# Kernel tuning notes

Hardware: AMD Instinct MI355X
Metric: run time of the kernel (lower is better)

The kernel has to match this reference:

```python
import math
import jax, jax.numpy as jnp
from jax import lax
import numpy as np

D_MODEL = 1024
BATCH = 16
SEQ = 2048
DEPTH = 1

A_HEADS = 8
A_HEAD_DIM = 64
IDX_HEADS = 8
IDX_DIM = 64
TOPK_MAX = 256
Q_BLOCK = 128
ROPE_THETA = 10000.0
B_HEADS = 4
B_KEY_DIM = 128
B_VAL_DIM = 128
CONV_WIDTH = 4
CHUNK = 64
D_FF = 2816
MACARON_WEIGHT = 0.5
DEEPNORM_ALPHA = (2.0 * DEPTH) ** 0.25
DEEPNORM_BETA = (8.0 * DEPTH) ** -0.25
LN_EPS = 1e-5
RMS_EPS = 1e-6
N_MOD = 9

MIX_WIDTH = A_HEADS * A_HEAD_DIM + B_HEADS * B_VAL_DIM
IN_SPLITS = (A_HEADS * A_HEAD_DIM, A_HEAD_DIM, A_HEAD_DIM,
             IDX_HEADS * IDX_DIM, IDX_DIM, IDX_HEADS,
             B_HEADS * B_KEY_DIM, B_HEADS * B_KEY_DIM, B_HEADS * B_VAL_DIM,
             B_HEADS * B_VAL_DIM, B_HEADS, B_HEADS)
IN_WIDTH = sum(IN_SPLITS)
CONV_CH = 2 * B_HEADS * B_KEY_DIM + B_HEADS * B_VAL_DIM


def layer_norm(x, g, b):
    xf = x.astype(jnp.float32)
    mu = jnp.mean(xf, axis=-1, keepdims=True)
    var = jnp.mean(jnp.square(xf - mu), axis=-1, keepdims=True)
    return ((xf - mu) * lax.rsqrt(var + LN_EPS) * g + b).astype(x.dtype)


def rms_norm(x, g):
    xf = x.astype(jnp.float32)
    return xf * lax.rsqrt(jnp.mean(jnp.square(xf), axis=-1, keepdims=True) + RMS_EPS) * g


def l2norm(t):
    tf = t.astype(jnp.float32)
    return tf * lax.rsqrt(jnp.sum(jnp.square(tf), axis=-1, keepdims=True) + RMS_EPS)


def modulate(x, shift, scale):
    return x * (1.0 + scale) + shift


def swiglu_ffn(u, w1, w3, w2):
    return (jax.nn.silu(u @ w1) * (u @ w3)) @ w2


def rope(t, positions):
    d = t.shape[-1]
    inv_freq = ROPE_THETA ** (-jnp.arange(0, d, 2, dtype=jnp.float32) / d)
    ang = positions.astype(jnp.float32)[..., None] * inv_freq
    cos = jnp.cos(ang)[:, :, None, :]
    sin = jnp.sin(ang)[:, :, None, :]
    tf = t.astype(jnp.float32)
    t1, t2 = tf[..., : d // 2], tf[..., d // 2:]
    return jnp.concatenate([t1 * cos - t2 * sin, t2 * cos + t1 * sin], axis=-1).astype(t.dtype)


def dsa_sparse_attention(q, k, v, q_idx, k_idx, w_idx):
    bsz, seq = q.shape[0], q.shape[1]
    n_sel = min(TOPK_MAX, seq // 4)
    nblk = seq // Q_BLOCK
    key_pos = jnp.arange(seq)
    b_idx = jnp.arange(bsz)[:, None, None]

    def to_blocks(t):
        return jnp.moveaxis(t.reshape((bsz, nblk, Q_BLOCK) + t.shape[2:]), 1, 0)

    def block(args):
        blk, qb, qib, wib = args
        q_pos = blk * Q_BLOCK + jnp.arange(Q_BLOCK)
        causal = key_pos[None, :] <= q_pos[:, None]
        rel = jax.nn.relu(jnp.einsum('bqhd,bsd->bqhs', qib, k_idx))
        score = jnp.einsum('bqh,bqhs->bqs', wib, rel).astype(jnp.float32)
        score = jnp.where(causal[None], score, -jnp.inf)
        _, sel = lax.top_k(score, n_sel)
        valid = sel <= q_pos[None, :, None]
        k_sel = k[b_idx, sel]
        v_sel = v[b_idx, sel]
        logits = jnp.einsum('bqhd,bqnd->bqhn', qb, k_sel).astype(jnp.float32) * (A_HEAD_DIM ** -0.5)
        logits = jnp.where(valid[:, :, None, :], logits, -jnp.inf)
        p = jax.nn.softmax(logits, axis=-1).astype(v.dtype)
        return jnp.einsum('bqhn,bqnd->bqhd', p, v_sel)

    out = lax.map(block, (jnp.arange(nblk), to_blocks(q), to_blocks(q_idx), to_blocks(w_idx)))
    return jnp.moveaxis(out, 0, 1).reshape(bsz, seq, A_HEADS * A_HEAD_DIM)


def causal_short_conv(u, w):
    n_ch = u.shape[-1]
    return lax.conv_general_dilated(u, w[:, None, :].astype(u.dtype), window_strides=(1,),
                                    padding=[(CONV_WIDTH - 1, 0)],
                                    dimension_numbers=('NWC', 'WIO', 'NWC'),
                                    feature_group_count=n_ch)


def gated_delta_rule_chunked(q, k, v, log_a, beta):
    bsz, seq, nh, dk = q.shape
    dv = v.shape[-1]
    nc = seq // CHUNK

    def chunks(t):
        t = t.astype(jnp.float32).reshape((bsz, nc, CHUNK, nh) + t.shape[3:])
        return jnp.moveaxis(t, 3, 1)

    q, k, v, log_a, beta = (chunks(t) for t in (q, k, v, log_a, beta))
    q = q * (dk ** -0.5)
    gam = jnp.cumsum(log_a, axis=-1)
    diff = gam[..., :, None] - gam[..., None, :]
    strict = jnp.tril(jnp.ones((CHUNK, CHUNK), dtype=bool), -1)
    incl = jnp.tril(jnp.ones((CHUNK, CHUNK), dtype=bool))
    dec_strict = jnp.where(strict, jnp.exp(jnp.where(strict, diff, 0.0)), 0.0)
    dec_incl = jnp.where(incl, jnp.exp(jnp.where(incl, diff, 0.0)), 0.0)
    g_cum = jnp.exp(gam)
    lower = beta[..., :, None] * jnp.einsum('bhnid,bhnjd->bhnij', k, k) * dec_strict
    t_mat = lower + jnp.eye(CHUNK, dtype=jnp.float32)
    w = lax.linalg.triangular_solve(t_mat, (beta * g_cum)[..., None] * k,
                                    left_side=True, lower=True, unit_diagonal=True)
    u = lax.linalg.triangular_solve(t_mat, beta[..., None] * v,
                                    left_side=True, lower=True, unit_diagonal=True)
    a_qk = jnp.einsum('bhnid,bhnjd->bhnij', q, k) * dec_incl
    q_dec = q * g_cum[..., None]
    k_dec = k * jnp.exp(gam[..., -1:] - gam)[..., None]
    g_last = g_cum[..., -1]

    def step(state, xs):
        w_c, u_c, aqk_c, qd_c, kd_c, gl_c = xs
        delta = u_c - w_c @ state
        out = qd_c @ state + aqk_c @ delta
        state = gl_c[..., None, None] * state + jnp.swapaxes(kd_c, -1, -2) @ delta
        return state, out

    xs = tuple(jnp.moveaxis(t, 2, 0) for t in (w, u, a_qk, q_dec, k_dec, g_last))
    state0 = jnp.zeros((bsz, nh, dk, dv), jnp.float32)
    _, out = lax.scan(step, state0, xs)
    out = jnp.moveaxis(out, 0, 2)
    return jnp.moveaxis(out, 1, 3).reshape(bsz, seq, nh, dv)


def hybrid_mixer(u, positions, w_in, conv_w, a_log, dt_bias, dn_norm_g, w_out):
    bsz, seq, _ = u.shape
    split_points = tuple(int(s) for s in np.cumsum(IN_SPLITS)[:-1])
    proj = u @ w_in
    a_q, a_k, a_v, i_q, i_k, i_w, b_q, b_k, b_v, b_z, b_a, b_b = jnp.split(proj, split_points, axis=-1)

    q = rope(a_q.reshape(bsz, seq, A_HEADS, A_HEAD_DIM), positions)
    k = rope(a_k[:, :, None, :], positions)[:, :, 0]
    qi = rope(i_q.reshape(bsz, seq, IDX_HEADS, IDX_DIM), positions)
    ki = rope(i_k[:, :, None, :], positions)[:, :, 0]
    wi = i_w * (IDX_HEADS ** -0.5 * IDX_DIM ** -0.5)
    attn_out = dsa_sparse_attention(q, k, a_v, qi, ki, wi)

    qkv = jax.nn.silu(causal_short_conv(jnp.concatenate([b_q, b_k, b_v], axis=-1), conv_w))
    dq, dk_, dv_ = jnp.split(qkv, (B_HEADS * B_KEY_DIM, 2 * B_HEADS * B_KEY_DIM), axis=-1)
    dq = l2norm(dq.reshape(bsz, seq, B_HEADS, B_KEY_DIM))
    dk_ = l2norm(dk_.reshape(bsz, seq, B_HEADS, B_KEY_DIM))
    dv_ = dv_.reshape(bsz, seq, B_HEADS, B_VAL_DIM)
    log_a = -jnp.exp(a_log.astype(jnp.float32)) * jax.nn.softplus((b_a + dt_bias).astype(jnp.float32))
    beta = jax.nn.sigmoid(b_b.astype(jnp.float32))
    dn = gated_delta_rule_chunked(dq, dk_, dv_, log_a, beta)
    gate = jax.nn.silu(b_z.reshape(bsz, seq, B_HEADS, B_VAL_DIM).astype(jnp.float32))
    dn_out = (rms_norm(dn, dn_norm_g) * gate).astype(u.dtype).reshape(bsz, seq, B_HEADS * B_VAL_DIM)

    return jnp.concatenate([attn_out, dn_out], axis=-1) @ w_out


def setup_inputs(seed: int = 0) -> dict:
    key = jax.random.key(seed)
    ks = jax.random.split(key, 24)
    D = D_MODEL

    def nrm(k, shape, scale):
        return jax.random.normal(k, shape, jnp.float32) * scale

    x = nrm(ks[0], (BATCH, SEQ, D), 1.0)
    c = nrm(ks[1], (BATCH, D), 1.0)
    positions = (jnp.arange(SEQ, dtype=jnp.int32)[None, :]
                 + jax.random.randint(ks[2], (BATCH, 1), 0, 64, dtype=jnp.int32))
    w_ada = nrm(ks[3], (DEPTH, D, N_MOD * D), 0.5 * D ** -0.5)
    b_ada = nrm(ks[4], (DEPTH, N_MOD * D), 0.02)
    ffn1_w1 = nrm(ks[5], (DEPTH, D, D_FF), D ** -0.5)
    ffn1_w3 = nrm(ks[6], (DEPTH, D, D_FF), D ** -0.5)
    ffn1_w2 = nrm(ks[7], (DEPTH, D_FF, D), DEEPNORM_BETA * D_FF ** -0.5)
    ln1_g = 1.0 + nrm(ks[8], (DEPTH, D), 0.02)
    ln1_b = nrm(ks[9], (DEPTH, D), 0.02)
    w_in = nrm(ks[10], (DEPTH, D, IN_WIDTH), D ** -0.5)
    conv_w = nrm(ks[11], (DEPTH, CONV_WIDTH, CONV_CH), CONV_WIDTH ** -0.5)
    a_log = jnp.log(jax.random.uniform(ks[12], (DEPTH, B_HEADS), jnp.float32, 1.0, 16.0))
    dt = jnp.exp(jax.random.uniform(ks[13], (DEPTH, B_HEADS), jnp.float32,
                                    math.log(1e-3), math.log(1e-1)))
    dt_bias = dt + jnp.log(-jnp.expm1(-dt))
    dn_norm_g = 1.0 + nrm(ks[14], (DEPTH, B_VAL_DIM), 0.02)
    w_out = nrm(ks[15], (DEPTH, MIX_WIDTH, D), DEEPNORM_BETA * MIX_WIDTH ** -0.5)
    ln2_g = 1.0 + nrm(ks[16], (DEPTH, D), 0.02)
    ln2_b = nrm(ks[17], (DEPTH, D), 0.02)
    ffn2_w1 = nrm(ks[18], (DEPTH, D, D_FF), D ** -0.5)
    ffn2_w3 = nrm(ks[19], (DEPTH, D, D_FF), D ** -0.5)
    ffn2_w2 = nrm(ks[20], (DEPTH, D_FF, D), DEEPNORM_BETA * D_FF ** -0.5)
    ln3_g = 1.0 + nrm(ks[21], (DEPTH, D), 0.02)
    ln3_b = nrm(ks[22], (DEPTH, D), 0.02)
    return {'x': x, 'c': c, 'positions': positions, 'w_ada': w_ada, 'b_ada': b_ada,
            'ffn1_w1': ffn1_w1, 'ffn1_w3': ffn1_w3, 'ffn1_w2': ffn1_w2, 'ln1_g': ln1_g, 'ln1_b': ln1_b,
            'w_in': w_in, 'conv_w': conv_w, 'a_log': a_log, 'dt_bias': dt_bias, 'dn_norm_g': dn_norm_g,
            'w_out': w_out, 'ln2_g': ln2_g, 'ln2_b': ln2_b,
            'ffn2_w1': ffn2_w1, 'ffn2_w3': ffn2_w3, 'ffn2_w2': ffn2_w2, 'ln3_g': ln3_g, 'ln3_b': ln3_b}


def reference(x, c, positions, w_ada, b_ada, ffn1_w1, ffn1_w3, ffn1_w2, ln1_g, ln1_b,
              w_in, conv_w, a_log, dt_bias, dn_norm_g, w_out, ln2_g, ln2_b,
              ffn2_w1, ffn2_w3, ffn2_w2, ln3_g, ln3_b):
    for layer in range(DEPTH):
        mod = (jax.nn.silu(c) @ w_ada[layer] + b_ada[layer])[:, None, :]
        sh1, sc1, g1, sh2, sc2, g2, sh3, sc3, g3 = jnp.split(mod, N_MOD, axis=-1)
        h = swiglu_ffn(modulate(x, sh1, sc1), ffn1_w1[layer], ffn1_w3[layer], ffn1_w2[layer])
        x = layer_norm(DEEPNORM_ALPHA * x + MACARON_WEIGHT * g1 * h, ln1_g[layer], ln1_b[layer])
        h = hybrid_mixer(modulate(x, sh2, sc2), positions, w_in[layer], conv_w[layer], a_log[layer],
                         dt_bias[layer], dn_norm_g[layer], w_out[layer])
        x = layer_norm(DEEPNORM_ALPHA * x + g2 * h, ln2_g[layer], ln2_b[layer])
        h = swiglu_ffn(modulate(x, sh3, sc3), ffn2_w1[layer], ffn2_w3[layer], ffn2_w2[layer])
        x = layer_norm(DEEPNORM_ALPHA * x + MACARON_WEIGHT * g3 * h, ln3_g[layer], ln3_b[layer])
    return x
```

## Files before the change

kernel.hip:

```cpp
#define MIXER 1
#define BARSEL 0
#define DUP 0
#include <hip/hip_runtime.h>
#include <hip/hip_cooperative_groups.h>
#include <cstdio>
#include <cstdint>
namespace pg8 {
#define PG8_LAS __attribute__((address_space(3)))
typedef unsigned short bf16_t;
typedef short bf16x8 __attribute__((ext_vector_type(8)));
typedef float f32x4 __attribute__((ext_vector_type(4)));
typedef unsigned u32x4 __attribute__((ext_vector_type(4)));
constexpr int BM = 256, BK = 64, HALF = 128, HTB = HALF * BK * 2  , STAGE_BYTES = 8 * HTB, NXCD = 8, WGM = 8;

__host__ __device__ __forceinline__ int lds_byte(int r, int c) { const int st = (r >> 4) * 2 + (c >> 5), rr = r & 15, cc = c & 31, ob = rr * 64 + cc * 2; return st * 1024 + (ob ^ (((ob >> 9) & 1) << 5)); }
__host__ __device__ __forceinline__ void stage_rc(int b, int& R, int& C) { const int st = b / 1024, sb = b % 1024, swz = sb ^ (((sb >> 9) & 1) << 5); R = (st >> 1) * 16 + swz / 64; C = (st & 1) * 32 + (swz % 64) / 2; }
__host__ __device__ __forceinline__ int perm32(int rho) { const int n = rho >> 4, i = rho & 15; return 8 * (i >> 2) + 4 * n + (i & 3); }

struct Unit { int pm, pn; };
struct Gemm { const bf16_t* A; const bf16_t* Bt; int M, N, K; };

struct StaticOrder {
    int nM, nN, nwg, G, c;
    __host__ __device__ void init(int M, int N, int G_, int c_) { nM = M / BM; nN = N / BM; nwg = nM * nN; G = G_; c = c_; }
// ... 351 lines not shown
        if (r < I_2) { transpose_item(A.f2w2, FF, D, W2B, id, scr, r, lane); continue; } r -= I_2;
        if (r < I_IN) { transpose_item(A.w_in, D, NIN, WIN, [](int n) { return win_dst(n); }, scr, r, lane); continue; } r -= I_IN;
        transpose_item(A.w_out, D, D, WOUT, id, scr, r, lane);
    }
    for (int i = gw * 64 + lane; i < 48 * 128; i += NGW * 64) { const int rr = i >> 7, ch = i & 127; const int row = rr < 16 ? 1136 + rr : 1248 + (rr - 16);
        *(v4u*)(WIN + (size_t)row * D + ch * 8) = (v4u){0u, 0u, 0u, 0u}; }
}
__device__ __forceinline__ void p0_rope(const Args& A, int tid, int bid, int G) {
    float* cs = (float*)(A.ws + WS_COS); float* sn = (float*)(A.ws + WS_SIN);
    for (int i = bid * NTHREADS + tid; i < T * 32; i += G * NTHREADS) {
        const int t = i >> 5, j = i & 31;
        const float inv = (float)exp2(-(double)j * (13.287712379549449 / 32.0));
        const float ang = (float)A.pos[t] * inv;
        const double x = (double)ang; const double q = rint(x * 0.6366197723675814); const double y = x - q * 1.5707963267948966;
        const double y2 = y * y;
        const double sy = y * (1.0 + y2 * (-1.0 / 6 + y2 * (1.0 / 120 + y2 * (-1.0 / 5040 + y2 * (1.0 / 362880 + y2 * (-1.0 / 39916800 + y2 * (1.0 / 6227020800.0)))))));
        const double cy = 1.0 + y2 * (-0.5 + y2 * (1.0 / 24 + y2 * (-1.0 / 720 + y2 * (1.0 / 40320 + y2 * (-1.0 / 3628800 + y2 * (1.0 / 479001600 + y2 * (-1.0 / 87178291200.0)))))));
        const int qi = ((int)q) & 3;
        const double sv = (qi == 0) ? sy : (qi == 1) ? cy : (qi == 2) ? -sy : -cy;
        const double cv = (qi == 0) ? cy : (qi == 1) ? -sy : (qi == 2) ? -cy : sy;
        cs[i] = (float)cv; sn[i] = (float)sv;
    }
}
__device__ __forceinline__ void p_modulate_rows(const float* X, bf16* U, const float* mod, int sh_off, int sc_off, int wave, int lane, int bid, int G) {
    const int gw = bid * NWAVES + wave, NGW = G * NWAVES;
    for (int m = gw; m < T; m += NGW) { const int b = m >> 11; const float* mb = mod + (size_t)b * NMOD;
        const f32x4* xr = (const f32x4*)(X + (size_t)m * D) + lane; unsigned long long* o8 = (unsigned long long*)(U + (size_t)m * D) + lane;
#pragma unroll
        for (int j = 0; j < 4; ++j) { const f32x4 v = xr[64 * j]; const f32x4 sh = *((const f32x4*)(mb + sh_off) + lane + 64 * j), sc = *((const f32x4*)(mb + sc_off) + lane + 64 * j);
            const f32x4 u = v * (sc + 1.0f) + sh; o8[64 * j] = (unsigned long long)pk2(u.x, u.y) | ((unsigned long long)pk2(u.z, u.w) << 32); } }
}
__device__ __forceinline__ void p_ln_rows(const float* Y, float* XO, bf16* U, const float* g, const float* bb, const float* mod, int sh_off, int sc_off, int wave, int lane, int bid, int G) {
    const int gw = bid * NWAVES + wave, NGW = G * NWAVES;
    for (int m = gw; m < T; m += NGW) { const int b = m >> 11; const float* mb = mod + (size_t)b * NMOD;
        const f32x4* yr = (const f32x4*)(Y + (size_t)m * D) + lane;
        f32x4 v[4]; float s = 0.f;
#pragma unroll
        for (int j = 0; j < 4; ++j) { v[j] = yr[64 * j]; s += (v[j].x + v[j].y) + (v[j].z + v[j].w); }
        const float mean = wave_sum(s) * (1.f / D); float s2 = 0.f;
#pragma unroll
        for (int j = 0; j < 4; ++j) { v[j] = v[j] - mean; s2 += (v[j].x * v[j].x + v[j].y * v[j].y) + (v[j].z * v[j].z + v[j].w * v[j].w); }
        const float rstd = 1.f / sqrtf(wave_sum(s2) * (1.f / D) + LN_EPS);
#pragma unroll
        for (int j = 0; j < 4; ++j) { const f32x4 gg = *((const f32x4*)g + lane + 64 * j), be = *((const f32x4*)bb + lane + 64 * j);
            const f32x4 xo = v[j] * rstd * gg + be;
            if (XO) *((f32x4*)(XO + (size_t)m * D) + lane + 64 * j) = xo;
            if (U) { const f32x4 sh = *((const f32x4*)(mb + sh_off) + lane + 64 * j), sc = *((const f32x4*)(mb + sc_off) + lane + 64 * j);
                const f32x4 u = xo * (sc + 1.0f) + sh; *((unsigned long long*)(U + (size_t)m * D) + lane + 64 * j) = (unsigned long long)pk2(u.x, u.y) | ((unsigned long long)pk2(u.z, u.w) << 32); } } }
}
#define RLX_AGENT __ATOMIC_RELAXED, __HIP_MEMORY_SCOPE_AGENT
struct XcdBarrier { unsigned* ctr; unsigned epoch; unsigned G; };
__device__ __forceinline__ void xcd_barrier(XcdBarrier& b) {
    asm volatile("s_waitcnt vmcnt(0)" ::: "memory");
    __syncthreads();
    b.epoch += 1u;
    if (threadIdx.x == 0) {
        __builtin_amdgcn_fence(__ATOMIC_RELEASE, "agent");
        asm volatile("s_waitcnt vmcnt(0)" ::: "memory");
        __hip_atomic_fetch_add(b.ctr, 1u, __ATOMIC_RELAXED, __HIP_MEMORY_SCOPE_AGENT);
        const unsigned want = b.epoch * b.G;
        while (__hip_atomic_load(b.ctr, __ATOMIC_RELAXED, __HIP_MEMORY_SCOPE_AGENT) < want) __builtin_amdgcn_s_sleep(2);
#ifdef BAR_DELAY
        for (int i = 0; i < BAR_DELAY; ++i) __builtin_amdgcn_s_sleep(127);
#endif
        __builtin_amdgcn_fence(__ATOMIC_ACQUIRE, "agent");
        asm volatile("s_waitcnt vmcnt(0)" ::: "memory");
    }
    __syncthreads();
}
#include <hip/hip_bf16.h>
#include <cmath>
// ... 219 lines not shown
#undef WAIT_BAR
}
typedef unsigned short us16;
#define GAS __attribute__((address_space(1)))
template <int CTRL> __device__ __forceinline__ int dpp_i(int v) { return __builtin_amdgcn_update_dpp(0, v, CTRL, 0xf, 0xf, true); }
template <int CTRL> __device__ __forceinline__ float dpp_f(float v) { return __builtin_bit_cast(float, __builtin_amdgcn_update_dpp(0, __builtin_bit_cast(int, v), CTRL, 0xf, 0xf, true)); }
__device__ __forceinline__ int row16_sum_i(int x) { x += dpp_i<0xB1>(x); x += dpp_i<0x4E>(x); x += dpp_i<0x141>(x); x += dpp_i<0x140>(x); return x; }
__device__ __forceinline__ float row16_sum_f(float x) { x += dpp_f<0xB1>(x); x += dpp_f<0x4E>(x); x += dpp_f<0x141>(x); x += dpp_f<0x140>(x); return x; }
__device__ __forceinline__ unsigned half32_sum_u(unsigned x) { int y = row16_sum_i((int)x); y += __shfl_xor(y, 16); return (unsigned)y; }
__device__ __forceinline__ unsigned half32_max_u(unsigned x) {
#pragma unroll
    for (int o = 1; o < 32; o <<= 1) { const unsigned y = (unsigned)__shfl_xor((int)x, o); x = x > y ? x : y; }
    return x; }
__device__ __forceinline__ unsigned half32_min_u(unsigned x) {
#pragma unroll
    for (int o = 1; o < 32; o <<= 1) { const unsigned y = (unsigned)__shfl_xor((int)x, o); x = x < y ? x : y; }
    return x; }
__device__ __forceinline__ int crow(int r, int hi) { return (r & 3) + 8 * (r >> 2) + 4 * hi; }
__device__ __forceinline__ constexpr int sig(int p) { return 16 * ((p & 7) >> 2) + 4 * (p >> 3) + (p & 3); }
__device__ __forceinline__ constexpr int sig_inv(int x) { return 8 * ((x >> 2) & 3) + 4 * (x >> 4) + (x & 3); }
__device__ __forceinline__ unsigned pkbf(float lo, float hi) { return pg8::cvt_pk_bf16(lo, hi); }

__device__ __forceinline__ void indexer_unit(const Args& A, LAS unsigned char* lds, int b, int qb, int wave, int lane) {
    const unsigned char* ws = A.ws;
    const bf16* QI = (const bf16*)(ws + WS_QI); const bf16* KI = (const bf16*)(ws + WS_KI); const float* SM = (const float*)(ws + WS_SM);
    unsigned* MASK = (unsigned*)(ws + WS_MASK);
    const int r = lane & 31, hi = lane >> 5; const int t0 = qb * 32; const size_t tb = (size_t)b * SEQ;
    const int jn = qb + 1;
    bf16x8 af[4];
    { const int a = r >> 3, hq = (r >> 2) & 1, i = r & 3; const int qq = 2 * hq + (a >> 1), head = 4 * (a & 1) + i;
      const bf16* p = QI + (tb + t0 + 4 * wave + qq) * 512 + head * 64 + 8 * hi;
#pragma unroll
      for (int s = 0; s < 4; ++s) af[s] = *(const bf16x8*)(p + 16 * s); }
    float wq[2][8];
#pragma unroll
    for (int q2 = 0; q2 < 2; ++q2) { const float* p = SM + (tb + t0 + 4 * wave + 2 * hi + q2) * 16; const f32x4 w0 = *(const f32x4*)p, w1 = *(const f32x4*)(p + 4);
        wq[q2][0] = w0[0]; wq[q2][1] = w0[1]; wq[q2][2] = w0[2]; wq[q2][3] = w0[3]; wq[q2][4] = w1[0]; wq[q2][5] = w1[1]; wq[q2][6] = w1[2]; wq[q2][7] = w1[3]; }
    unsigned key[2][64];
    const int qloc0 = 4 * wave + 2 * hi;
    const GAS bf16* kp = (const GAS bf16*)(KI + (tb + r) * 64 + 8 * hi);
    bf16x8 cur[4], nxt[4];
#pragma unroll
    for (int s = 0; s < 4; ++s) { cur[s] = *(const GAS bf16x8*)(kp + 16 * s); nxt[s] = cur[s]; }
    int jn1 = jn; asm volatile("" : "+s"(jn1));
#pragma unroll
    for (int j = 0; j < 64; ++j) {
        if (j < jn1) {
            kp += 32 * 64; asm volatile("" : "+v"(kp));
            if (j + 1 < jn1) {
#pragma unroll
                for (int s = 0; s < 4; ++s) nxt[s] = *(const GAS bf16x8*)(kp + 16 * s);
            }
            f32x16 c = {};
#pragma unroll
            for (int s = 0; s < 4; ++s) c = __builtin_amdgcn_mfma_f32_32x32x16_bf16(af[s], cur[s], c, 0, 0, 0);
#pragma unroll
            for (int q2 = 0; q2 < 2; ++q2) { float s = 0.f;
#pragma unroll
                for (int hh = 0; hh < 8; ++hh) s += wq[q2][hh] * __builtin_fmaxf(c[8 * q2 + hh], 0.f);
                s += 0.0f;
                const unsigned u = __builtin_bit_cast(unsigned, s); unsigned k = (u >> 31) ? ~u : (u | 0x80000000u);
                if (j == jn1 - 1 && r > qloc0 + q2) k = 0u;
                key[q2][j] = k; }
#pragma unroll
            for (int s = 0; s < 4; ++s) cur[s] = nxt[s];
            __builtin_amdgcn_sched_barrier(0);
        } else { key[0][j] = 0u; key[1][j] = 0u; }
    }
    unsigned lo[2], hv[2], ksel[2];
#pragma unroll
    for (int q2 = 0; q2 < 2; ++q2) { unsigned mx = 0u, mn = 0xffffffffu;
#pragma unroll
        for (int j = 0; j < 64; ++j) { const unsigned k = key[q2][j]; mx = k > mx ? k : mx; const unsigned k1 = k - 1u; mn = k1 < mn ? k1 : mn; }
        hv[q2] = half32_max_u(mx); lo[q2] = half32_min_u(mn) + 1u; const int tq = t0 + qloc0 + q2; ksel[q2] = (unsigned)(tq + 1 < 256 ? tq + 1 : 256); if (tq + 1 <= 256) hv[q2] = lo[q2]; }
    int jn2 = jn; asm volatile("" : "+s"(jn2));
    while (__any((lo[0] < hv[0]) || (lo[1] < hv[1]))) {
        unsigned mid[2]; mid[0] = lo[0] + ((hv[0] - lo[0] + 1u) >> 1); mid[1] = lo[1] + ((hv[1] - lo[1] + 1u) >> 1);
        unsigned c0 = 0u, c1 = 0u;
#pragma unroll
        for (int jc = 0; jc < 8; ++jc) { if (8 * jc < jn2) {
#pragma unroll
            for (int j = 8 * jc; j < 8 * jc + 8; ++j) { c0 += (key[0][j] >= mid[0]) ? 1u : 0u; c1 += (key[1][j] >= mid[1]) ? 1u : 0u; } } }
        const unsigned tot = half32_sum_u(c0 | (c1 << 16));
        const unsigned t0c = tot & 0xffffu, t1c = tot >> 16;
        if (lo[0] < hv[0]) { if (t0c >= ksel[0]) lo[0] = mid[0]; else hv[0] = mid[0] - 1u; if (t0c == ksel[0]) hv[0] = mid[0]; }
        if (lo[1] < hv[1]) { if (t1c >= ksel[1]) lo[1] = mid[1]; else hv[1] = mid[1] - 1u; if (t1c == ksel[1]) hv[1] = mid[1]; }
    }
    unsigned need[2];
    { unsigned c0 = 0u, c1 = 0u;
#pragma unroll
// ... 11 lines not shown
#pragma unroll
            for (int q2 = 0; q2 < 2; ++q2) { const unsigned k = key[q2][j]; const bool gt = k > lo[q2], eq = (k == lo[q2]);
                const unsigned long long be = __ballot(eq); const unsigned hm = hi ? (unsigned)(be >> 32) : (unsigned)be;
                const unsigned rank = run[q2] + (unsigned)__builtin_popcount(hm & ltmask); run[q2] += (unsigned)__builtin_popcount(hm);
                const bool sel = gt || (eq && rank < need[q2]);
                const unsigned long long bs = __ballot(sel); const unsigned sw = hi ? (unsigned)(bs >> 32) : (unsigned)bs;
                lm[q2 * 64 + j] = sw; }
            __builtin_amdgcn_sched_barrier(0);
        }
    }
#pragma unroll
    for (int q2 = 0; q2 < 2; ++q2) { unsigned* mp = MASK + (tb + t0 + qloc0 + q2) * 64; mp[r] = lm[q2 * 64 + r]; mp[32 + r] = lm[q2 * 64 + 32 + r]; }
    LDS_WAIT();
}
__device__ __forceinline__ void p6_indexer(const Args& A, LAS unsigned char* lds, int tid, int wave, int lane, int bid, int G) {
    for (int u = bid, it = 0; u < BATCH * 64; u += G, ++it) {
        int b, qb;
        if (G == 256) { b = bid >> 4; const int rr = bid & 15; qb = (it == 0) ? rr : (it == 1) ? 31 - rr : (it == 2) ? 32 + rr : 63 - rr; }
        else { b = u >> 6; qb = u & 63; }
        indexer_unit(A, lds, b, qb, wave, lane);
    }
}

constexpr int DN_L = 0, DN_KB = 65536, DN_QB = 82944, DN_SC = 100352;
__device__ __forceinline__ void dn_prep_unit(const Args& A, LAS unsigned char* lds, int b, int n, int h, int tid, int wave, int lane) {
    unsigned char* ws = A.ws;
    const bf16* B4 = (const bf16*)(ws + WS_B4); const float* SM = (const float*)(ws + WS_SM);
    bf16* NEGW = (bf16*)A.out; bf16* QD = NEGW + (size_t)T * 512; bf16* KDT = QD + (size_t)T * 512; bf16* UB = KDT + (size_t)T * 512;
    bf16* AQK = (bf16*)(ws + WS_AQK); float* GL = (float*)(ws + WS_GL);
    const int cu = (b * 32 + n) * 4 + h; const size_t tokb = (size_t)b * SEQ + 64 * n;
    { unsigned lb = (unsigned)(uintptr_t)lds; asm volatile("" : "+v"(lb)); lds = (LAS unsigned char*)(uintptr_t)lb; }
    LAS float* sq = (LAS float*)(lds + DN_L);
    LAS float* Lm = (LAS float*)(lds + DN_L);
    LAS us16* kb = (LAS us16*)(lds + DN_KB); LAS us16* qbuf = (LAS us16*)(lds + DN_QB);
    LAS float* s_la = (LAS float*)(lds + DN_SC);
    LAS float* s_beta = s_la + 64; LAS float* s_eg = s_la + 128; LAS float* s_ekd = s_la + 192; LAS float* s_rn = s_la + 256;
    float val[64];
    const int grp = tid >> 7, c = tid & 127;
    if (grp < 3) {
        const int col = grp * 512 + h * 128 + c;
        const float cw0 = A.conv_w[0 * 1536 + col], cw1 = A.conv_w[1 * 1536 + col], cw2 = A.conv_w[2 * 1536 + col], cw3 = A.conv_w[3 * 1536 + col];
        const bf16* src = B4 + tokb * 2048 + col;
        unsigned short xin[67];
        { const GAS bf16* sp = (const GAS bf16*)src - 3 * 2048;
          if (n > 0) { xin[0] = sp[0]; xin[1] = sp[2048]; xin[2] = sp[4096]; } else { xin[0] = 0; xin[1] = 0; xin[2] = 0; }
          sp += 3 * 2048;
#pragma unroll
          for (int i = 0; i < 64; ++i) { xin[3 + i] = *sp; sp += 2048; asm volatile("" : "+v"(sp)); } }
#pragma unroll
        for (int i = 0; i < 64; ++i) { const float y = cw0 * bf2f(xin[i]) + cw1 * bf2f(xin[i + 1]) + cw2 * bf2f(xin[i + 2]) + cw3 * bf2f(xin[i + 3]); val[i] = pg8::silu_f(y); }
        if (grp < 2) {
#pragma unroll
            for (int i = 0; i < 64; ++i) sq[(grp * 64 + i) * 128 + c] = val[i] * val[i];
        }
    } else {
#pragma unroll
        for (int i = 0; i < 64; ++i) val[i] = 0.f;
        if (c < 64) { const float* sm = SM + (tokb + c) * 16; const float ba = sm[8 + h], bb = sm[12 + h];
            const float z = ba + A.dt_bias[h]; const float sp = (z > 20.f) ? z : log1pf(__expf(z));
            s_la[c] = -__expf(A.a_log[h]) * sp; s_beta[c] = 1.0f / (1.0f + __expf(-bb)); }
    }
    __syncthreads();
    { const int row = tid >> 2, part = tid & 3; const LAS float* p = sq + row * 128 + 32 * part; float s = 0.f;
#pragma unroll
      for (int i = 0; i < 32; ++i) s += p[i];
      s += __shfl_xor(s, 1); s += __shfl_xor(s, 2);
      if (part == 0) s_rn[row] = 1.0f / sqrtf(s + RMS_EPS); }
    if (wave == 7) {
        float g = s_la[lane];
#pragma unroll
        for (int o = 1; o < 64; o <<= 1) { const float t = __shfl_up(g, o); if (lane >= o) g += t; }
        const float g63 = __shfl(g, 63);
        s_la[lane] = g; s_eg[lane] = __expf(g); s_ekd[lane] = __expf(g63 - g);
        if (lane == 0) GL[cu] = __expf(g63);
    }
    __syncthreads();
    if (grp == 0) {
#pragma unroll
        for (int i = 0; i < 64; ++i) { val[i] *= s_rn[i] * 0.08838834764831845f; qbuf[i * 136 + c] = (us16)f2bf(val[i]); }
        bf16* qd = QD + tokb * 512 + h * 128 + 32 * (c >> 5) + sig_inv(c & 31);
#pragma unroll
        for (int i = 0; i < 64; ++i) { *qd = (bf16)f2bf(val[i] * s_eg[i]); qd += 512; asm volatile("" : "+v"(qd)); }
    } else if (grp == 1) {
#pragma unroll
        for (int i = 0; i < 64; ++i) { val[i] *= s_rn[64 + i]; kb[i * 136 + c] = (us16)f2bf(val[i]); }
        bf16* kd = KDT + ((size_t)cu * 128 + c) * 64;
#pragma unroll
        for (int p8 = 0; p8 < 8; ++p8) { v4u o;
#define KDV(pp) (val[32 * ((8 * p8 + (pp)) >> 5) + sig((8 * p8 + (pp)) & 31)] * s_ekd[32 * ((8 * p8 + (pp)) >> 5) + sig((8 * p8 + (pp)) & 31)])
            o.x = pk2(KDV(0), KDV(1)); o.y = pk2(KDV(2), KDV(3)); o.z = pk2(KDV(4), KDV(5)); o.w = pk2(KDV(6), KDV(7));
#undef KDV
            *(v4u*)(kd + 8 * p8) = o; }
    }
    __syncthreads();
    if (wave < 6) {
        const int tI = (wave % 3) >= 1 ? 1 : 0, tJ = (wave % 3) == 2 ? 1 : 0; const bool isq = wave >= 3;
        const int r = lane & 31, hi = lane >> 5;
        const LAS us16* ap = (isq ? qbuf : kb) + (32 * tI + r) * 136 + 8 * hi; const LAS us16* bp = kb + (32 * tJ + r) * 136 + 8 * hi;
        f32x16 cacc = {};
#pragma unroll
        for (int s = 0; s < 8; ++s) { const bf16x8 a = *(const LAS bf16x8*)(ap + 16 * s), bb = *(const LAS bf16x8*)(bp + 16 * s); cacc = __builtin_amdgcn_mfma_f32_32x32x16_bf16(a, bb, cacc, 0, 0, 0); }
        const int j = 32 * tJ + r; const float gj = s_la[j];
#pragma unroll
        for (int reg = 0; reg < 16; ++reg) { const int i = 32 * tI + crow(reg, hi); const float gi = s_la[i];
            if (!isq) { const bool m = j < i; const float v = m ? s_beta[i] * cacc[reg] * __expf(m ? gi - gj : 0.f) : 0.f; Lm[i * 68 + j] = v; }
            else { const bool m = j <= i; const float v = m ? cacc[reg] * __expf(m ? gi - gj : 0.f) : 0.f; AQK[(size_t)cu * 4096 + i * 64 + 32 * tJ + sig_inv(r)] = (bf16)f2bf(v); } }
    } else if (wave == 6) {
        for (int e = lane; e < 32 * 32 / 8; e += 64) { const int i = e >> 2, ch = e & 3; *(v4u*)(AQK + (size_t)cu * 4096 + i * 64 + 32 + 8 * ch) = (v4u){0u, 0u, 0u, 0u}; }
    }
    __syncthreads();
    if (grp == 1 || grp == 2) {
#pragma unroll
        for (int i = 0; i < 64; ++i) val[i] *= (grp == 1) ? s_beta[i] * s_eg[i] : s_beta[i];
#pragma unroll
        for (int i = 1; i < 64; ++i) { float a0 = 0.f, a1 = 0.f, a2 = 0.f, a3 = 0.f;
#pragma unroll
            for (int m4 = 0; m4 < (i + 3) / 4; ++m4) { const f32x4 l4 = *(const LAS f32x4*)(Lm + i * 68 + 4 * m4);
                a0 += l4[0] * val[4 * m4];
                if (4 * m4 + 1 < i) a1 += l4[1] * val[4 * m4 + 1];
                if (4 * m4 + 2 < i) a2 += l4[2] * val[4 * m4 + 2];
                if (4 * m4 + 3 < i) a3 += l4[3] * val[4 * m4 + 3]; }
            val[i] -= (a0 + a1) + (a2 + a3); }
        if (grp == 1) { bf16* wp = NEGW + tokb * 512 + h * 128 + 32 * (c >> 5) + sig_inv(c & 31);
#pragma unroll
            for (int i = 0; i < 64; ++i) { *wp = (bf16)f2bf(-val[i]); wp += 512; asm volatile("" : "+v"(wp)); }
        } else { bf16* up = UB + tokb * 512 + h * 128 + c;
#pragma unroll
            for (int i = 0; i < 64; ++i) { *up = (bf16)f2bf(val[i]); up += 512; asm volatile("" : "+v"(up)); } }
    }
    __syncthreads();
}
__device__ __forceinline__ void p6_dn_prep(const Args& A, LAS unsigned char* lds, int tid, int wave, int lane, int bid, int G) {
    for (int u = bid; u < BATCH * 32 * 4; u += G) { const int h = u & 3, n = (u >> 2) & 31, b = u >> 7; dn_prep_unit(A, lds, b, n, h, tid, wave, lane); }
}

constexpr int SC_W = 0, SC_QD = 17408, SC_AQK = 34816, SC_KDT = 44032, SC_U = 62464, SC_BUF = 66560, SC_XS = 2 * SC_BUF;
__device__ __forceinline__ void dn_scan_unit(const Args& A, LAS unsigned char* lds, int b, int h, int q4, int tid, int wave, int lane) {
    unsigned char* ws = A.ws;
    const bf16* NEGW = (const bf16*)A.out; const bf16* QD = NEGW + (size_t)T * 512; const bf16* KDT = QD + (size_t)T * 512; const bf16* UB = KDT + (size_t)T * 512;
    const bf16* AQK = (const bf16*)(ws + WS_AQK); const float* GL = (const float*)(ws + WS_GL);
    bf16* DN = (bf16*)(ws + WS_QI); float* SSQ = (float*)(ws + WS_SM);
    { unsigned lb = (unsigned)(uintptr_t)lds; asm volatile("" : "+v"(lb)); lds = (LAS unsigned char*)(uintptr_t)lb; }
    const size_t tok0 = (size_t)b * SEQ; const int cu0 = (b * 32) * 4 + h;
    if (wave >= 2) {
        const int tl = tid - 128;
        const GAS unsigned char* src[10]; unsigned dst[10], stride[10];
#pragma unroll
        for (int k = 0; k < 10; ++k) { const int p = tl + 384 * k;
            if (p < 1024) { const int row = p >> 4, c = p & 15; src[k] = (const GAS unsigned char*)(NEGW + (tok0 + row) * 512 + h * 128 + 8 * c); dst[k] = SC_W + row * 272 + 16 * c; stride[k] = 64 * 512 * 2; }
            else if (p < 2048) { const int pp = p - 1024, row = pp >> 4, c = pp & 15; src[k] = (const GAS unsigned char*)(QD + (tok0 + row) * 512 + h * 128 + 8 * c); dst[k] = SC_QD + row * 272 + 16 * c; stride[k] = 64 * 512 * 2; }
            else if (p < 2560) { const int pp = p - 2048, row = pp >> 3, c = pp & 7; src[k] = (const GAS unsigned char*)(AQK + (size_t)cu0 * 4096 + row * 64 + 8 * c); dst[k] = SC_AQK + row * 144 + 16 * c; stride[k] = 4 * 4096 * 2; }
            else if (p < 3584) { const int pp = p - 2560, row = pp >> 3, c = pp & 7; src[k] = (const GAS unsigned char*)(KDT + ((size_t)cu0 * 128 + row) * 64 + 8 * c); dst[k] = SC_KDT + row * 144 + 16 * c; stride[k] = 4 * 128 * 64 * 2; }
            else { const int pp = p - 3584, row = pp >> 2, c = pp & 3; src[k] = (const GAS unsigned char*)(UB + (tok0 + row) * 512 + h * 128 + 32 * q4 + 8 * c); dst[k] = SC_U + row * 64 + 16 * c; stride[k] = 64 * 512 * 2; } }
        for (int n = 0; n <= 32; ++n) {
            if (n < 32) { v4u v[10];
#pragma unroll
                for (int k = 0; k < 10; ++k) { v[k] = *(const GAS v4u*)src[k]; src[k] += stride[k]; }
                LAS unsigned char* bufp = lds + (n & 1) * SC_BUF;
#pragma unroll
                for (int k = 0; k < 10; ++k) *(LAS v4u*)(bufp + dst[k]) = v[k]; }
// ... 231 lines not shown
```

Measured before the change: 2.706 ms.

## Batch LN/modulate rows per wave, stage indexer keys in LDS, blocked DeltaNet solve

Several independent changes. The LayerNorm and modulate row loops now give each wave blocks of 16 rows, hoist the gain, bias and shift/scale loads, prefetch the next row, and use a DPP-based wave sum. The indexer loads its keys cooperatively into double-buffered LDS in chunks of 8 instead of streaming them per lane from global memory. The DeltaNet prep splits the causal conv load into halves, rotates the LDS reads for the RMS reduction, and replaces the serial 64-step triangular solve with a 16-row blocked solve that uses f32 MFMA for the off-diagonal updates. These add extra barriers and change the LDS layout, with some risk to register pressure and occupancy.

New measurement: 2.475 ms. -8.5%, faster.

```diff
diff --git a/kernel.hip b/kernel.hip
--- a/kernel.hip
+++ b/kernel.hip
@@ -397,31 +397,62 @@
         cs[i] = (float)cv; sn[i] = (float)sv;
     }
 }
+template <int CTRL> __device__ __forceinline__ float dppf(float v) { return __builtin_bit_cast(float, __builtin_amdgcn_update_dpp(0, __builtin_bit_cast(int, v), CTRL, 0xf, 0xf, true)); }
+__device__ __forceinline__ float wave_sum_fast(float x) {
+    x += dppf<0xB1>(x); x += dppf<0x4E>(x); x += dppf<0x141>(x); x += dppf<0x140>(x);
+    x += __shfl_xor(x, 16); x += __shfl_xor(x, 32); return x; }
+constexpr int ROWS_PER_WAVE = 16;
 __device__ __forceinline__ void p_modulate_rows(const float* X, bf16* U, const float* mod, int sh_off, int sc_off, int wave, int lane, int bid, int G) {
+    asm volatile("" : "+v"(lane));
     const int gw = bid * NWAVES + wave, NGW = G * NWAVES;
-    for (int m = gw; m < T; m += NGW) { const int b = m >> 11; const float* mb = mod + (size_t)b * NMOD;
-        const f32x4* xr = (const f32x4*)(X + (size_t)m * D) + lane; unsigned long long* o8 = (unsigned long long*)(U + (size_t)m * D) + lane;
-#pragma unroll
-        for (int j = 0; j < 4; ++j) { const f32x4 v = xr[64 * j]; const f32x4 sh = *((const f32x4*)(mb + sh_off) + lane + 64 * j), sc = *((const f32x4*)(mb + sc_off) + lane + 64 * j);
-            const f32x4 u = v * (sc + 1.0f) + sh; o8[64 * j] = (unsigned long long)pk2(u.x, u.y) | ((unsigned long long)pk2(u.z, u.w) << 32); } }
+    for (int blk = gw; blk < T / ROWS_PER_WAVE; blk += NGW) { const int m0 = blk * ROWS_PER_WAVE; const int b = m0 >> 11; const float* mb = mod + (size_t)b * NMOD;
+        f32x4 sh[4], sc[4];
+#pragma unroll
+        for (int j = 0; j < 4; ++j) { sh[j] = *((const f32x4*)(mb + sh_off) + lane + 64 * j); sc[j] = *((const f32x4*)(mb + sc_off) + lane + 64 * j) + 1.0f; }
+        f32x4 v[4], nx[4];
+#pragma unroll
+        for (int j = 0; j < 4; ++j) v[j] = *((const f32x4*)(X + (size_t)m0 * D) + lane + 64 * j);
+        for (int r = 0; r < ROWS_PER_WAVE; ++r) { const int m = m0 + r;
+            if (r + 1 < ROWS_PER_WAVE) {
+#pragma unroll
+                for (int j = 0; j < 4; ++j) nx[j] = *((const f32x4*)(X + (size_t)(m + 1) * D) + lane + 64 * j); }
+            unsigned long long* o8 = (unsigned long long*)(U + (size_t)m * D) + lane;
+#pragma unroll
+            for (int j = 0; j < 4; ++j) { const f32x4 u = v[j] * sc[j] + sh[j]; o8[64 * j] = (unsigned long long)pk2(u.x, u.y) | ((unsigned long long)pk2(u.z, u.w) << 32); }
+#pragma unroll
+            for (int j = 0; j < 4; ++j) v[j] = nx[j]; } }
 }
 __device__ __forceinline__ void p_ln_rows(const float* Y, float* XO, bf16* U, const float* g, const float* bb, const float* mod, int sh_off, int sc_off, int wave, int lane, int bid, int G) {
+    asm volatile("" : "+v"(lane));
     const int gw = bid * NWAVES + wave, NGW = G * NWAVES;
-    for (int m = gw; m < T; m += NGW) { const int b = m >> 11; const float* mb = mod + (size_t)b * NMOD;
-        const f32x4* yr = (const f32x4*)(Y + (size_t)m * D) + lane;
-        f32x4 v[4]; float s = 0.f;
-#pragma unroll
-        for (int j = 0; j < 4; ++j) { v[j] = yr[64 * j]; s += (v[j].x + v[j].y) + (v[j].z + v[j].w); }
-        const float mean = wave_sum(s) * (1.f / D); float s2 = 0.f;
-#pragma unroll
-        for (int j = 0; j < 4; ++j) { v[j] = v[j] - mean; s2 += (v[j].x * v[j].x + v[j].y * v[j].y) + (v[j].z * v[j].z + v[j].w * v[j].w); }
-        const float rstd = 1.f / sqrtf(wave_sum(s2) * (1.f / D) + LN_EPS);
-#pragma unroll
-        for (int j = 0; j < 4; ++j) { const f32x4 gg = *((const f32x4*)g + lane + 64 * j), be = *((const f32x4*)bb + lane + 64 * j);
-            const f32x4 xo = v[j] * rstd * gg + be;
-            if (XO) *((f32x4*)(XO + (size_t)m * D) + lane + 64 * j) = xo;
-            if (U) { const f32x4 sh = *((const f32x4*)(mb + sh_off) + lane + 64 * j), sc = *((const f32x4*)(mb + sc_off) + lane + 64 * j);
-                const f32x4 u = xo * (sc + 1.0f) + sh; *((unsigned long long*)(U + (size_t)m * D) + lane + 64 * j) = (unsigned long long)pk2(u.x, u.y) | ((unsigned long long)pk2(u.z, u.w) << 32); } } }
+    f32x4 gg[4], be[4];
+#pragma unroll
+    for (int j = 0; j < 4; ++j) { gg[j] = *((const f32x4*)g + lane + 64 * j); be[j] = *((const f32x4*)bb + lane + 64 * j); }
+    for (int blk = gw; blk < T / ROWS_PER_WAVE; blk += NGW) { const int m0 = blk * ROWS_PER_WAVE; const int b = m0 >> 11; const float* mb = mod + (size_t)b * NMOD;
+        f32x4 sh[4], sc[4];
+        if (U) {
+#pragma unroll
+            for (int j = 0; j < 4; ++j) { sh[j] = *((const f32x4*)(mb + sh_off) + lane + 64 * j); sc[j] = *((const f32x4*)(mb + sc_off) + lane + 64 * j) + 1.0f; } }
+        f32x4 v[4], nx[4];
+#pragma unroll
+        for (int j = 0; j < 4; ++j) v[j] = *((const f32x4*)(Y + (size_t)m0 * D) + lane + 64 * j);
+        for (int r = 0; r < ROWS_PER_WAVE; ++r) { const int m = m0 + r;
+            if (r + 1 < ROWS_PER_WAVE) {
+#pragma unroll
+                for (int j = 0; j < 4; ++j) nx[j] = *((const f32x4*)(Y + (size_t)(m + 1) * D) + lane + 64 * j); }
+            float s = 0.f;
+#pragma unroll
+            for (int j = 0; j < 4; ++j) s += (v[j].x + v[j].y) + (v[j].z + v[j].w);
+            const float mean = wave_sum_fast(s) * (1.f / D); float s2 = 0.f;
+#pragma unroll
+            for (int j = 0; j < 4; ++j) { v[j] = v[j] - mean; s2 += (v[j].x * v[j].x + v[j].y * v[j].y) + (v[j].z * v[j].z + v[j].w * v[j].w); }
+            const float rstd = 1.f / sqrtf(wave_sum_fast(s2) * (1.f / D) + LN_EPS);
+#pragma unroll
+            for (int j = 0; j < 4; ++j) { const f32x4 xo = v[j] * rstd * gg[j] + be[j];
+                if (XO) *((f32x4*)(XO + (size_t)m * D) + lane + 64 * j) = xo;
+                if (U) { const f32x4 u = xo * sc[j] + sh[j]; *((unsigned long long*)(U + (size_t)m * D) + lane + 64 * j) = (unsigned long long)pk2(u.x, u.y) | ((unsigned long long)pk2(u.z, u.w) << 32); } }
+#pragma unroll
+            for (int j = 0; j < 4; ++j) v[j] = nx[j]; } }
 }
 #define RLX_AGENT __ATOMIC_RELAXED, __HIP_MEMORY_SCOPE_AGENT
 struct XcdBarrier { unsigned* ctr; unsigned epoch; unsigned G; };
@@ -687,6 +718,7 @@
 __device__ __forceinline__ unsigned pkbf(float lo, float hi) { return pg8::cvt_pk_bf16(lo, hi); }
 
 __device__ __forceinline__ void indexer_unit(const Args& A, LAS unsigned char* lds, int b, int qb, int wave, int lane) {
+    { int t_ = wave * 64 + lane; asm volatile("" : "+v"(t_)); lane = t_ & 63; wave = __builtin_amdgcn_readfirstlane(t_ >> 6); }
     const unsigned char* ws = A.ws;
     const bf16* QI = (const bf16*)(ws + WS_QI); const bf16* KI = (const bf16*)(ws + WS_KI); const float* SM = (const float*)(ws + WS_SM);
     unsigned* MASK = (unsigned*)(ws + WS_MASK);
@@ -703,34 +735,52 @@
         wq[q2][0] = w0[0]; wq[q2][1] = w0[1]; wq[q2][2] = w0[2]; wq[q2][3] = w0[3]; wq[q2][4] = w1[0]; wq[q2][5] = w1[1]; wq[q2][6] = w1[2]; wq[q2][7] = w1[3]; }
     unsigned key[2][64];
     const int qloc0 = 4 * wave + 2 * hi;
-    const GAS bf16* kp = (const GAS bf16*)(KI + (tb + r) * 64 + 8 * hi);
-    bf16x8 cur[4], nxt[4];
-#pragma unroll
-    for (int s = 0; s < 4; ++s) { cur[s] = *(const GAS bf16x8*)(kp + 16 * s); nxt[s] = cur[s]; }
+    { unsigned lb = (unsigned)(uintptr_t)lds; asm volatile("" : "+v"(lb)); lds = (LAS unsigned char*)(uintptr_t)lb; }
+    const int tid = wave * 64 + lane;
+    const int nch = (jn + 7) >> 3;
+    const GAS unsigned char* ksrc[4]; unsigned kdst[4];
+#pragma unroll
+    for (int k = 0; k < 4; ++k) { const int p = tid + 512 * k, row = p >> 3, c = p & 7; ksrc[k] = (const GAS unsigned char*)(KI + (tb + row) * 64 + 8 * c); kdst[k] = 8192 + row * 144 + 16 * c; }
+    { v4u v[4];
+#pragma unroll
+      for (int k = 0; k < 4; ++k) { v[k] = *(const GAS v4u*)ksrc[k]; ksrc[k] += 256 * 128; }
+#pragma unroll
+      for (int k = 0; k < 4; ++k) *(LAS v4u*)(lds + kdst[k]) = v[k]; }
+    __syncthreads();
     int jn1 = jn; asm volatile("" : "+s"(jn1));
-#pragma unroll
-    for (int j = 0; j < 64; ++j) {
-        if (j < jn1) {
-            kp += 32 * 64; asm volatile("" : "+v"(kp));
-            if (j + 1 < jn1) {
-#pragma unroll
-                for (int s = 0; s < 4; ++s) nxt[s] = *(const GAS bf16x8*)(kp + 16 * s);
+    const unsigned boff = 8192 + r * 144 + 16 * hi;
+#pragma unroll
+    for (int c = 0; c < 8; ++c) {
+        if (c < nch) {
+            v4u v[4];
+            if (c + 1 < nch) {
+#pragma unroll
+                for (int k = 0; k < 4; ++k) { v[k] = *(const GAS v4u*)ksrc[k]; ksrc[k] += 256 * 128; } }
+            const LAS unsigned char* bp = lds + boff + (c & 1) * 36864;
+#pragma unroll
+            for (int jj = 0; jj < 8; ++jj) { const int j = 8 * c + jj;
+                if (j < jn1) {
+                    f32x16 cc = {};
+#pragma unroll
+                    for (int s = 0; s < 4; ++s) { const bf16x8 bfr = *(const LAS bf16x8*)(bp + jj * 32 * 144 + 32 * s); cc = __builtin_amdgcn_mfma_f32_32x32x16_bf16(af[s], bfr, cc, 0, 0, 0); }
+#pragma unroll
+                    for (int q2 = 0; q2 < 2; ++q2) { float sm = 0.f;
+#pragma unroll
+                        for (int hh = 0; hh < 8; ++hh) sm += wq[q2][hh] * __builtin_fmaxf(cc[8 * q2 + hh], 0.f);
+                        sm += 0.0f;
+                        const unsigned u = __builtin_bit_cast(unsigned, sm); unsigned k = (u >> 31) ? ~u : (u | 0x80000000u);
+                        if (j == jn1 - 1 && r > qloc0 + q2) k = 0u;
+                        key[q2][j] = k; }
+                } else { key[0][j] = 0u; key[1][j] = 0u; }
             }
-            f32x16 c = {};
-#pragma unroll
-            for (int s = 0; s < 4; ++s) c = __builtin_amdgcn_mfma_f32_32x32x16_bf16(af[s], cur[s], c, 0, 0, 0);
-#pragma unroll
-            for (int q2 = 0; q2 < 2; ++q2) { float s = 0.f;
-#pragma unroll
-                for (int hh = 0; hh < 8; ++hh) s += wq[q2][hh] * __builtin_fmaxf(c[8 * q2 + hh], 0.f);
-                s += 0.0f;
-                const unsigned u = __builtin_bit_cast(unsigned, s); unsigned k = (u >> 31) ? ~u : (u | 0x80000000u);
-                if (j == jn1 - 1 && r > qloc0 + q2) k = 0u;
-                key[q2][j] = k; }
-#pragma unroll
-            for (int s = 0; s < 4; ++s) cur[s] = nxt[s];
-            __builtin_amdgcn_sched_barrier(0);
-        } else { key[0][j] = 0u; key[1][j] = 0u; }
+            if (c + 1 < nch) {
+#pragma unroll
+                for (int k = 0; k < 4; ++k) *(LAS v4u*)(lds + kdst[k] + ((c + 1) & 1) * 36864) = v[k]; }
+            __syncthreads();
+        } else {
+#pragma unroll
+            for (int jj = 0; jj < 8; ++jj) { key[0][8 * c + jj] = 0u; key[1][8 * c + jj] = 0u; }
+        }
     }
     unsigned lo[2], hv[2], ksel[2];
 #pragma unroll
@@ -788,15 +838,18 @@
     }
 }
 
-constexpr int DN_L = 0, DN_KB = 65536, DN_QB = 82944, DN_SC = 100352;
+constexpr int DN_X = 0, DN_KB = 69632, DN_QB = 87040, DN_L = 104448, DN_SC = 121856;
 __device__ __forceinline__ void dn_prep_unit(const Args& A, LAS unsigned char* lds, int b, int n, int h, int tid, int wave, int lane) {
+    asm volatile("" : "+v"(tid)); lane = tid & 63; wave = __builtin_amdgcn_readfirstlane(tid >> 6);
     unsigned char* ws = A.ws;
     const bf16* B4 = (const bf16*)(ws + WS_B4); const float* SM = (const float*)(ws + WS_SM);
     bf16* NEGW = (bf16*)A.out; bf16* QD = NEGW + (size_t)T * 512; bf16* KDT = QD + (size_t)T * 512; bf16* UB = KDT + (size_t)T * 512;
     bf16* AQK = (bf16*)(ws + WS_AQK); float* GL = (float*)(ws + WS_GL);
     const int cu = (b * 32 + n) * 4 + h; const size_t tokb = (size_t)b * SEQ + 64 * n;
     { unsigned lb = (unsigned)(uintptr_t)lds; asm volatile("" : "+v"(lb)); lds = (LAS unsigned char*)(uintptr_t)lb; }
-    LAS float* sq = (LAS float*)(lds + DN_L);
+    LAS float* sq = (LAS float*)(lds + DN_X);
+    LAS float* Xm = (LAS float*)(lds + DN_X);
+    LAS float* Um = (LAS float*)(lds + DN_QB);
     LAS float* Lm = (LAS float*)(lds + DN_L);
     LAS us16* kb = (LAS us16*)(lds + DN_KB); LAS us16* qbuf = (LAS us16*)(lds + DN_QB);
     LAS float* s_la = (LAS float*)(lds + DN_SC);
@@ -807,14 +860,18 @@
         const int col = grp * 512 + h * 128 + c;
         const float cw0 = A.conv_w[0 * 1536 + col], cw1 = A.conv_w[1 * 1536 + col], cw2 = A.conv_w[2 * 1536 + col], cw3 = A.conv_w[3 * 1536 + col];
         const bf16* src = B4 + tokb * 2048 + col;
-        unsigned short xin[67];
-        { const GAS bf16* sp = (const GAS bf16*)src - 3 * 2048;
-          if (n > 0) { xin[0] = sp[0]; xin[1] = sp[2048]; xin[2] = sp[4096]; } else { xin[0] = 0; xin[1] = 0; xin[2] = 0; }
-          sp += 3 * 2048;
-#pragma unroll
-          for (int i = 0; i < 64; ++i) { xin[3 + i] = *sp; sp += 2048; asm volatile("" : "+v"(sp)); } }
-#pragma unroll
-        for (int i = 0; i < 64; ++i) { const float y = cw0 * bf2f(xin[i]) + cw1 * bf2f(xin[i + 1]) + cw2 * bf2f(xin[i + 2]) + cw3 * bf2f(xin[i + 3]); val[i] = pg8::silu_f(y); }
+        const GAS bf16* sp = (const GAS bf16*)src - 3 * 2048;
+#pragma unroll
+        for (int hb = 0; hb < 2; ++hb) {
+            unsigned short xin[35];
+            if (hb == 0 && n == 0) { xin[0] = 0; xin[1] = 0; xin[2] = 0; } else { xin[0] = sp[0]; xin[1] = sp[2048]; xin[2] = sp[4096]; }
+            { const GAS bf16* sq_ = sp + 3 * 2048;
+#pragma unroll
+              for (int i = 0; i < 32; ++i) { xin[3 + i] = *sq_; sq_ += 2048; asm volatile("" : "+v"(sq_)); } }
+#pragma unroll
+            for (int i = 0; i < 32; ++i) { const float y = cw0 * bf2f(xin[i]) + cw1 * bf2f(xin[i + 1]) + cw2 * bf2f(xin[i + 2]) + cw3 * bf2f(xin[i + 3]); val[32 * hb + i] = pg8::silu_f(y); }
+            sp += 32 * 2048; asm volatile("" : "+v"(sp));
+        }
         if (grp < 2) {
 #pragma unroll
             for (int i = 0; i < 64; ++i) sq[(grp * 64 + i) * 128 + c] = val[i] * val[i];
@@ -827,10 +884,10 @@
             s_la[c] = -__expf(A.a_log[h]) * sp; s_beta[c] = 1.0f / (1.0f + __expf(-bb)); }
     }
     __syncthreads();
-    { const int row = tid >> 2, part = tid & 3; const LAS float* p = sq + row * 128 + 32 * part; float s = 0.f;
-#pragma unroll
-      for (int i = 0; i < 32; ++i) s += p[i];
-      s += __shfl_xor(s, 1); s += __shfl_xor(s, 2);
+    { const int row = tid >> 2, part = tid & 3; const LAS float* p = sq + row * 128 + 32 * part; const int rot = row + 8 * part; float s = 0.f;
+#pragma unroll
+      for (int i = 0; i < 32; ++i) s += p[(i + rot) & 31];
+      s += dpp_f<0xB1>(s); s += dpp_f<0x4E>(s);
       if (part == 0) s_rn[row] = 1.0f / sqrtf(s + RMS_EPS); }
     if (wave == 7) {
         float g = s_la[lane];
@@ -844,19 +901,19 @@
     if (grp == 0) {
 #pragma unroll
         for (int i = 0; i < 64; ++i) { val[i] *= s_rn[i] * 0.08838834764831845f; qbuf[i * 136 + c] = (us16)f2bf(val[i]); }
-        bf16* qd = QD + tokb * 512 + h * 128 + 32 * (c >> 5) + sig_inv(c & 31);
+        GAS bf16* qd = (GAS bf16*)(QD + tokb * 512 + h * 128 + 32 * (c >> 5) + sig_inv(c & 31));
 #pragma unroll
         for (int i = 0; i < 64; ++i) { *qd = (bf16)f2bf(val[i] * s_eg[i]); qd += 512; asm volatile("" : "+v"(qd)); }
     } else if (grp == 1) {
 #pragma unroll
         for (int i = 0; i < 64; ++i) { val[i] *= s_rn[64 + i]; kb[i * 136 + c] = (us16)f2bf(val[i]); }
-        bf16* kd = KDT + ((size_t)cu * 128 + c) * 64;
+        GAS bf16* kd = (GAS bf16*)(KDT + ((size_t)cu * 128 + c) * 64);
 #pragma unroll
         for (int p8 = 0; p8 < 8; ++p8) { v4u o;
 #define KDV(pp) (val[32 * ((8 * p8 + (pp)) >> 5) + sig((8 * p8 + (pp)) & 31)] * s_ekd[32 * ((8 * p8 + (pp)) >> 5) + sig((8 * p8 + (pp)) & 31)])
             o.x = pk2(KDV(0), KDV(1)); o.y = pk2(KDV(2), KDV(3)); o.z = pk2(KDV(4), KDV(5)); o.w = pk2(KDV(6), KDV(7));
 #undef KDV
-            *(v4u*)(kd + 8 * p8) = o; }
+            *(GAS v4u*)(kd + 8 * p8) = o; }
     }
     __syncthreads();
     if (wave < 6) {
@@ -865,34 +922,58 @@
         const LAS us16* ap = (isq ? qbuf : kb) + (32 * tI + r) * 136 + 8 * hi; const LAS us16* bp = kb + (32 * tJ + r) * 136 + 8 * hi;
         f32x16 cacc = {};
 #pragma unroll
-        for (int s = 0; s < 8; ++s) { const bf16x8 a = *(const LAS bf16x8*)(ap + 16 * s), bb = *(const LAS bf16x8*)(bp + 16 * s); cacc = __builtin_amdgcn_mfma_f32_32x32x16_bf16(a, bb, cacc, 0, 0, 0); }
+        for (int s = 0; s < 8; ++s) { const bf16x8 a = *(const LAS bf16x8*)(ap + 16 * s), bb = *(const LAS bf16x8*)(bp + 16 * s); cacc = __builtin_amdgcn_mfma_f32_32x32x16_bf16(a, bb, cacc, 0, 0, 0);
+            if (s & 1) __builtin_amdgcn_sched_barrier(0); }
         const int j = 32 * tJ + r; const float gj = s_la[j];
-#pragma unroll
-        for (int reg = 0; reg < 16; ++reg) { const int i = 32 * tI + crow(reg, hi); const float gi = s_la[i];
-            if (!isq) { const bool m = j < i; const float v = m ? s_beta[i] * cacc[reg] * __expf(m ? gi - gj : 0.f) : 0.f; Lm[i * 68 + j] = v; }
-            else { const bool m = j <= i; const float v = m ? cacc[reg] * __expf(m ? gi - gj : 0.f) : 0.f; AQK[(size_t)cu * 4096 + i * 64 + 32 * tJ + sig_inv(r)] = (bf16)f2bf(v); } }
+        GAS bf16* aq = (GAS bf16*)(AQK + (size_t)cu * 4096 + (32 * tI + 4 * hi) * 64 + 32 * tJ + sig_inv(r)); asm volatile("" : "+v"(aq));
+#pragma unroll
+        for (int reg = 0; reg < 16; ++reg) { const int i = 32 * tI + crow(reg, hi); const float gi = s_la[i]; const float cv = cacc[reg];
+            if (!isq) { const bool m = j < i; const float v = m ? s_beta[i] * cv * __expf(m ? gi - gj : 0.f) : 0.f; Lm[i * 68 + j] = v; }
+            else { const bool m = j <= i; const float v = m ? cv * __expf(m ? gi - gj : 0.f) : 0.f; aq[((reg & 3) + 8 * (reg >> 2)) * 64] = (bf16)f2bf(v); } }
     } else if (wave == 6) {
-        for (int e = lane; e < 32 * 32 / 8; e += 64) { const int i = e >> 2, ch = e & 3; *(v4u*)(AQK + (size_t)cu * 4096 + i * 64 + 32 + 8 * ch) = (v4u){0u, 0u, 0u, 0u}; }
+        for (int e = lane; e < 32 * 32 / 8; e += 64) { const int i = e >> 2, ch = e & 3; *(GAS v4u*)(AQK + (size_t)cu * 4096 + i * 64 + 32 + 8 * ch) = (v4u){0u, 0u, 0u, 0u}; }
     }
     __syncthreads();
-    if (grp == 1 || grp == 2) {
+    const bool colthr = (grp == 1 || grp == 2); const int xcol = tid - 128;
+    if (colthr) {
 #pragma unroll
         for (int i = 0; i < 64; ++i) val[i] *= (grp == 1) ? s_beta[i] * s_eg[i] : s_beta[i];
-#pragma unroll
-        for (int i = 1; i < 64; ++i) { float a0 = 0.f, a1 = 0.f, a2 = 0.f, a3 = 0.f;
-#pragma unroll
-            for (int m4 = 0; m4 < (i + 3) / 4; ++m4) { const f32x4 l4 = *(const LAS f32x4*)(Lm + i * 68 + 4 * m4);
-                a0 += l4[0] * val[4 * m4];
-                if (4 * m4 + 1 < i) a1 += l4[1] * val[4 * m4 + 1];
-                if (4 * m4 + 2 < i) a2 += l4[2] * val[4 * m4 + 2];
-                if (4 * m4 + 3 < i) a3 += l4[3] * val[4 * m4 + 3]; }
-            val[i] -= (a0 + a1) + (a2 + a3); }
-        if (grp == 1) { bf16* wp = NEGW + tokb * 512 + h * 128 + 32 * (c >> 5) + sig_inv(c & 31);
-#pragma unroll
-            for (int i = 0; i < 64; ++i) { *wp = (bf16)f2bf(-val[i]); wp += 512; asm volatile("" : "+v"(wp)); }
-        } else { bf16* up = UB + tokb * 512 + h * 128 + c;
-#pragma unroll
-            for (int i = 0; i < 64; ++i) { *up = (bf16)f2bf(val[i]); up += 512; asm volatile("" : "+v"(up)); } }
+    }
+    GAS bf16* outp = (GAS bf16*)((grp == 1) ? (NEGW + tokb * 512 + h * 128 + 32 * (c >> 5) + sig_inv(c & 31)) : (UB + tokb * 512 + h * 128 + c));
+    const float osign = (grp == 1) ? -1.0f : 1.0f;
+#pragma unroll
+    for (int I = 0; I < 4; ++I) {
+        if (I > 0) {
+            const int fr = lane & 15, g = lane >> 4;
+#pragma unroll
+            for (int ct = 0; ct < 2; ++ct) { const int c16 = 2 * wave + ct; f32x4 acc = (f32x4){0.f, 0.f, 0.f, 0.f};
+#pragma unroll
+                for (int kk = 0; kk < 4 * I; ++kk) { const float a = Lm[(16 * I + fr) * 68 + 4 * kk + g]; const float bq = Xm[(4 * kk + g) * 272 + 16 * c16 + fr];
+                    acc = __builtin_amdgcn_mfma_f32_16x16x4f32(a, bq, acc, 0, 0, 0); }
+#pragma unroll
+                for (int rho = 0; rho < 4; ++rho) Um[(4 * g + rho) * 272 + 16 * c16 + fr] = acc[rho]; }
+            __syncthreads();
+        }
+        if (colthr) {
+            if (I > 0) {
+#pragma unroll
+                for (int r = 0; r < 16; ++r) val[16 * I + r] -= Um[r * 272 + xcol]; }
+#pragma unroll
+            for (int r = 1; r < 16; ++r) { const int i = 16 * I + r; float a0 = 0.f, a1 = 0.f, a2 = 0.f, a3 = 0.f;
+#pragma unroll
+                for (int m4 = 0; m4 < (r + 3) / 4; ++m4) { const f32x4 l4 = *(const LAS f32x4*)(Lm + i * 68 + 16 * I + 4 * m4);
+                    a0 += l4[0] * val[16 * I + 4 * m4];
+                    if (4 * m4 + 1 < r) a1 += l4[1] * val[16 * I + 4 * m4 + 1];
+                    if (4 * m4 + 2 < r) a2 += l4[2] * val[16 * I + 4 * m4 + 2];
+                    if (4 * m4 + 3 < r) a3 += l4[3] * val[16 * I + 4 * m4 + 3]; }
+                val[i] -= (a0 + a1) + (a2 + a3); }
+#pragma unroll
+            for (int r = 0; r < 16; ++r) { *outp = (bf16)f2bf(osign * val[16 * I + r]); outp += 512; asm volatile("" : "+v"(outp)); }
+            if (I < 3) {
+#pragma unroll
+                for (int r = 0; r < 16; ++r) Xm[(16 * I + r) * 272 + xcol] = val[16 * I + r]; }
+        }
+        if (I < 3) __syncthreads();
     }
     __syncthreads();
 }
@@ -902,6 +983,7 @@
 
 constexpr int SC_W = 0, SC_QD = 17408, SC_AQK = 34816, SC_KDT = 44032, SC_U = 62464, SC_BUF = 66560, SC_XS = 2 * SC_BUF;
 __device__ __forceinline__ void dn_scan_unit(const Args& A, LAS unsigned char* lds, int b, int h, int q4, int tid, int wave, int lane) {
+    asm volatile("" : "+v"(tid)); lane = tid & 63; wave = __builtin_amdgcn_readfirstlane(tid >> 6);
     unsigned char* ws = A.ws;
     const bf16* NEGW = (const bf16*)A.out; const bf16* QD = NEGW + (size_t)T * 512; const bf16* KDT = QD + (size_t)T * 512; const bf16* UB = KDT + (size_t)T * 512;
     const bf16* AQK = (const bf16*)(ws + WS_AQK); const float* GL = (const float*)(ws + WS_GL);
```
